# Optimization experiments

Measured on AMD Instinct MI355X. Metric: run time of the kernel, lower is better.

Reference implementation:

```python
import math
import jax, jax.numpy as jnp
from jax import lax

D_MODEL = 1024
BATCH = 8
SEQ = 2048
DEPTH = 1
DEC_BATCH = 32
DEC_SEQ = 32
PAST_LEN = 4096

CHUNK = 64
Q_BLOCK = 128
D_INNER = 2 * D_MODEL
SSM_HEAD_DIM = 64
SSM_HEADS = D_INNER // SSM_HEAD_DIM
SSM_GROUPS = 8
HEADS_PER_GROUP = SSM_HEADS // SSM_GROUPS
SSM_STATE = 128
CONV_WIDTH = 4
CONV_DIM = D_INNER + 2 * SSM_GROUPS * SSM_STATE
MLA_HEADS = 16
QK_NOPE = 128
QK_ROPE = 64
V_HEAD = 128
Q_RANK = 512
KV_RANK = 512
ROPE_THETA = 10000.0
ATTN_SCALE = (QK_NOPE + QK_ROPE) ** -0.5
D_FF = 4 * D_MODEL
RMS_EPS = 1e-6
LN_EPS = 1e-5
ALPHA = (2 * DEPTH) ** 0.25
BETA = (8 * DEPTH) ** -0.25
IN_SPLITS = [2 * D_MODEL,
             2 * D_MODEL + D_INNER,
             2 * D_MODEL + D_INNER + CONV_DIM,
             2 * D_MODEL + D_INNER + CONV_DIM + SSM_HEADS,
             2 * D_MODEL + D_INNER + CONV_DIM + SSM_HEADS + Q_RANK]
IN_COLS = 2 * D_MODEL + D_INNER + CONV_DIM + SSM_HEADS + Q_RANK + KV_RANK + QK_ROPE


def _rmsnorm(t):
    tf = t.astype(jnp.float32)
    return (tf * lax.rsqrt(jnp.mean(tf * tf, axis=-1, keepdims=True) + RMS_EPS)).astype(t.dtype)


def _layernorm(t, g, b):
    tf = t.astype(jnp.float32)
    mu = jnp.mean(tf, axis=-1, keepdims=True)
    var = jnp.mean(jnp.square(tf - mu), axis=-1, keepdims=True)
    return ((tf - mu) * lax.rsqrt(var + LN_EPS)).astype(t.dtype) * g + b


def _rope(t, pos):
    inv = ROPE_THETA ** (-jnp.arange(0, QK_ROPE, 2, dtype=jnp.float32) / QK_ROPE)
    ang = pos.astype(jnp.float32)[:, None] * inv[None, :]
    cos = jnp.cos(ang)[None, :, None, :].astype(t.dtype)
    sin = jnp.sin(ang)[None, :, None, :].astype(t.dtype)
    t1, t2 = jnp.split(t, 2, axis=-1)
    return jnp.concatenate([t1 * cos - t2 * sin, t1 * sin + t2 * cos], axis=-1)


def _causal_conv(xbc, conv_state, conv_w, conv_b):
    L = xbc.shape[1]
    xp = jnp.concatenate([conv_state, xbc], axis=1)
    out = conv_b + sum(xp[:, k:k + L] * conv_w[k] for k in range(CONV_WIDTH))
    return jax.nn.silu(out), xp[:, L:]


def _ssd(xh, dt, a, bm, cm, s0, chunk):
    bsz, L = xh.shape[:2]
    nc = L // chunk

    def blocks(t):
        return jnp.moveaxis(t.reshape(bsz, nc, chunk, *t.shape[2:]), 1, 0)

    causal = jnp.tril(jnp.ones((chunk, chunk), dtype=bool))[None, :, :, None, None]

    def step(s, inp):
        xc, dtc, bc, cc = inp
        dtype = xc.dtype
        acum = jnp.cumsum((dtc * a).astype(jnp.float32), axis=1)
        seg = jnp.where(causal, acum[:, :, None] - acum[:, None, :], -jnp.inf)
        xdt = xc * dtc[..., None]
        cb = jnp.einsum('bign,bjgn->bijg', cc, bc)
        y = jnp.einsum('bijg,bijgr,bjgrp->bigrp', cb, jnp.exp(seg).astype(dtype), xdt)
        y = y + jnp.einsum('bign,bgrpn->bigrp', cc, s) * jnp.exp(acum).astype(dtype)[..., None]
        w_end = jnp.exp(acum[:, -1:] - acum).astype(dtype)
        s_new = (s * jnp.exp(acum[:, -1]).astype(dtype)[..., None, None]
                 + jnp.einsum('bjgr,bjgn,bjgrp->bgrpn', w_end, bc, xdt))
        return s_new.astype(s.dtype), y

    s_fin, ys = lax.scan(step, s0, (blocks(xh), blocks(dt), blocks(bm), blocks(cm)))
    return jnp.moveaxis(ys, 0, 1).reshape(xh.shape), s_fin


def _mla_attend(q_nope, q_pe, ckv, kpe, w_uk, w_uv, q_pos, k_pos):
    q_lat = jnp.einsum('bqhd,chd->bqhc', q_nope, w_uk)
    s = (jnp.einsum('bqhc,bkc->bhqk', q_lat, ckv)
         + jnp.einsum('bqhr,bkr->bhqk', q_pe, kpe)).astype(jnp.float32) * ATTN_SCALE
    mask = (k_pos[None, :] // CHUNK) <= (q_pos[:, None] // CHUNK)
    p = jax.nn.softmax(jnp.where(mask[None, None], s, -jnp.inf), axis=-1).astype(ckv.dtype)
    o_lat = jnp.einsum('bhqk,bkc->bqhc', p, ckv)
    return jnp.einsum('bqhc,chv->bqhv', o_lat, w_uv)


def _layer(x, pos0, lp, past):
    bsz, L, _ = x.shape
    dtype = x.dtype
    proj = x @ lp['w_in']
    gate_pre, z, xbc, dt_raw, q_a, kv_a = jnp.split(proj, IN_SPLITS, axis=-1)
    g_ssm, g_mla = jnp.split(jax.nn.sigmoid(gate_pre + lp['b_gate']), 2, axis=-1)
    pos = pos0 + jnp.arange(L, dtype=jnp.int32)

    if past is None:
        conv_state = jnp.zeros((bsz, CONV_WIDTH - 1, CONV_DIM), dtype)
        s0 = jnp.zeros((bsz, SSM_GROUPS, HEADS_PER_GROUP, SSM_HEAD_DIM, SSM_STATE), dtype)
        chunk = CHUNK
    else:
        conv_state = past['conv']
        s0 = past['ssm'].reshape(bsz, SSM_GROUPS, HEADS_PER_GROUP, SSM_HEAD_DIM, SSM_STATE)
        chunk = L
    xbc, conv_new = _causal_conv(xbc, conv_state, lp['conv_w'], lp['conv_b'])
    xs, bm, cm = jnp.split(xbc, [D_INNER, D_INNER + SSM_GROUPS * SSM_STATE], axis=-1)
    xh = xs.reshape(bsz, L, SSM_GROUPS, HEADS_PER_GROUP, SSM_HEAD_DIM)
    bm = bm.reshape(bsz, L, SSM_GROUPS, SSM_STATE)
    cm = cm.reshape(bsz, L, SSM_GROUPS, SSM_STATE)
    dt = jax.nn.softplus(dt_raw + lp['dt_bias']).reshape(bsz, L, SSM_GROUPS, HEADS_PER_GROUP)
    a = -jnp.exp(lp['a_log']).reshape(SSM_GROUPS, HEADS_PER_GROUP)
    yh, s_fin = _ssd(xh, dt, a, bm, cm, s0, chunk)
    yh = yh + xh * lp['d_skip'].reshape(SSM_GROUPS, HEADS_PER_GROUP, 1)
    yg = (yh.reshape(bsz, L, D_INNER) * jax.nn.silu(z)).reshape(bsz, L, SSM_GROUPS, D_INNER // SSM_GROUPS)
    yg = _rmsnorm(yg).reshape(bsz, L, D_INNER) * lp['ssm_norm_g']
    y_ssm = yg @ lp['w_ssm_proj']

    q = ((_rmsnorm(q_a) * lp['q_norm_g']) @ lp['w_q_b']).reshape(bsz, L, MLA_HEADS, QK_NOPE + QK_ROPE)
    q_nope, q_pe = jnp.split(q, [QK_NOPE], axis=-1)
    q_pe = _rope(q_pe, pos)
    ckv, kpe = jnp.split(kv_a, [KV_RANK], axis=-1)
    ckv = _rmsnorm(ckv) * lp['kv_norm_g']
    kpe = _rope(kpe[:, :, None, :], pos)[:, :, 0, :]
    if past is None:
        def block(i):
            q0 = i * Q_BLOCK
            return _mla_attend(lax.dynamic_slice_in_dim(q_nope, q0, Q_BLOCK, axis=1),
                               lax.dynamic_slice_in_dim(q_pe, q0, Q_BLOCK, axis=1),
                               ckv, kpe, lp['w_uk'], lp['w_uv'],
                               q0 + jnp.arange(Q_BLOCK, dtype=jnp.int32), pos)
        o = lax.map(block, jnp.arange(L // Q_BLOCK, dtype=jnp.int32))
        o = jnp.moveaxis(o, 0, 1).reshape(bsz, L, MLA_HEADS * V_HEAD)
    else:
        ckv_all = jnp.concatenate([past['ckv'], ckv], axis=1)
        kpe_all = jnp.concatenate([past['kpe'], kpe], axis=1)
        k_pos = jnp.arange(ckv_all.shape[1], dtype=jnp.int32)
        o = _mla_attend(q_nope, q_pe, ckv_all, kpe_all, lp['w_uk'], lp['w_uv'], pos, k_pos)
        o = o.reshape(bsz, L, MLA_HEADS * V_HEAD)
    y_mla = o @ lp['w_mla_proj']

    mix = (g_ssm * y_ssm + g_mla * y_mla) @ lp['w_out']
    h = _layernorm(ALPHA * x + mix, lp['ln1_g'], lp['ln1_b'])
    ff = jnp.square(jax.nn.relu(h @ lp['w_up'])) @ lp['w_down']
    y = _layernorm(ALPHA * h + ff, lp['ln2_g'], lp['ln2_b'])
    s_fin = s_fin.reshape(bsz, SSM_HEADS, SSM_HEAD_DIM, SSM_STATE)
    return y, ckv, kpe, s_fin, conv_new


def setup_inputs(seed: int = 0) -> dict:
    key = jax.random.key(seed)
    ks = jax.random.split(key, 32)
    f32 = jnp.float32
    nrm = lambda k, shape, s: jax.random.normal(k, shape, f32) * s
    dt0 = jnp.exp(jax.random.uniform(ks[8], (DEPTH, SSM_HEADS), f32) * (math.log(0.1) - math.log(0.001)) + math.log(0.001))
    return {
        'x_prompt': nrm(ks[0], (BATCH, SEQ, D_MODEL), 1.0),
        'x_sample': nrm(ks[1], (DEC_BATCH, DEC_SEQ, D_MODEL), 1.0),
        'cache_ckv': nrm(ks[2], (DEPTH, DEC_BATCH, PAST_LEN, KV_RANK), 1.0),
        'cache_kpe': nrm(ks[3], (DEPTH, DEC_BATCH, PAST_LEN, QK_ROPE), 1.0),
        'state_ssm': nrm(ks[4], (DEPTH, DEC_BATCH, SSM_HEADS, SSM_HEAD_DIM, SSM_STATE), 0.5),
        'state_conv': nrm(ks[5], (DEPTH, DEC_BATCH, CONV_WIDTH - 1, CONV_DIM), 1.0),
        'w_in': nrm(ks[6], (DEPTH, D_MODEL, IN_COLS), D_MODEL ** -0.5),
        'b_gate': nrm(ks[7], (DEPTH, 2 * D_MODEL), 0.02),
        'conv_w': nrm(ks[9], (DEPTH, CONV_WIDTH, CONV_DIM), CONV_WIDTH ** -0.5),
        'conv_b': nrm(ks[10], (DEPTH, CONV_DIM), 0.02),
        'dt_bias': dt0 + jnp.log(-jnp.expm1(-dt0)),
        'a_log': jnp.log(jax.random.uniform(ks[11], (DEPTH, SSM_HEADS), f32, 1.0, 16.0)),
        'd_skip': 1.0 + nrm(ks[12], (DEPTH, SSM_HEADS), 0.02),
        'ssm_norm_g': 1.0 + nrm(ks[13], (DEPTH, D_INNER), 0.02),
        'w_ssm_proj': nrm(ks[14], (DEPTH, D_INNER, D_MODEL), BETA * D_INNER ** -0.5),
        'q_norm_g': 1.0 + nrm(ks[15], (DEPTH, Q_RANK), 0.02),
        'w_q_b': nrm(ks[16], (DEPTH, Q_RANK, MLA_HEADS * (QK_NOPE + QK_ROPE)), Q_RANK ** -0.5),
        'kv_norm_g': 1.0 + nrm(ks[17], (DEPTH, KV_RANK), 0.02),
        'w_uk': nrm(ks[18], (DEPTH, KV_RANK, MLA_HEADS, QK_NOPE), KV_RANK ** -0.5),
        'w_uv': nrm(ks[19], (DEPTH, KV_RANK, MLA_HEADS, V_HEAD), BETA * KV_RANK ** -0.5),
        'w_mla_proj': nrm(ks[20], (DEPTH, MLA_HEADS * V_HEAD, D_MODEL), BETA * (MLA_HEADS * V_HEAD) ** -0.5),
        'w_out': nrm(ks[21], (DEPTH, D_MODEL, D_MODEL), BETA * D_MODEL ** -0.5),
        'ln1_g': 1.0 + nrm(ks[22], (DEPTH, D_MODEL), 0.02),
        'ln1_b': nrm(ks[23], (DEPTH, D_MODEL), 0.02),
        'w_up': nrm(ks[24], (DEPTH, D_MODEL, D_FF), BETA * D_MODEL ** -0.5),
        'w_down': nrm(ks[25], (DEPTH, D_FF, D_MODEL), BETA * D_FF ** -0.5),
        'ln2_g': 1.0 + nrm(ks[26], (DEPTH, D_MODEL), 0.02),
        'ln2_b': nrm(ks[27], (DEPTH, D_MODEL), 0.02),
    }


def reference(x_prompt, x_sample, cache_ckv, cache_kpe, state_ssm, state_conv,
              w_in, b_gate, conv_w, conv_b, dt_bias, a_log, d_skip, ssm_norm_g, w_ssm_proj,
              q_norm_g, w_q_b, kv_norm_g, w_uk, w_uv, w_mla_proj, w_out,
              ln1_g, ln1_b, w_up, w_down, ln2_g, ln2_b):
    yp, ys = x_prompt, x_sample
    st_p, st_s = [], []
    for i in range(DEPTH):
        lp = dict(w_in=w_in[i], b_gate=b_gate[i], conv_w=conv_w[i], conv_b=conv_b[i],
                  dt_bias=dt_bias[i], a_log=a_log[i], d_skip=d_skip[i], ssm_norm_g=ssm_norm_g[i],
                  w_ssm_proj=w_ssm_proj[i], q_norm_g=q_norm_g[i], w_q_b=w_q_b[i],
                  kv_norm_g=kv_norm_g[i], w_uk=w_uk[i], w_uv=w_uv[i], w_mla_proj=w_mla_proj[i],
# ... rest of the reference not shown
```

## Files before the change

kernel.hip:

```cpp
#include <hip/hip_runtime.h>
#include <cstdio>
#include <cstdint>

#ifndef MK_PER_PHASE
#define MK_PER_PHASE 0
#endif

#ifndef DIAG_REP
#define DIAG_REP 0
#endif
#ifndef DIAG_DUP_G1
#define DIAG_DUP_G1 1
#define DIAG_DUP_G2 1
#define DIAG_DUP_SSD 1
#define DIAG_DUP_ATT 0
#endif
#define NREP(k) (((DIAG_REP >> (k)) & 1) ? 2 : 1)
#define LAS __attribute__((address_space(3)))
#define GAS __attribute__((address_space(1)))
typedef unsigned short bf16_t;
typedef short bf16x8 __attribute__((ext_vector_type(8)));
typedef float f32x4 __attribute__((ext_vector_type(4)));
typedef float f32x2 __attribute__((ext_vector_type(2)));
typedef unsigned u32x4 __attribute__((ext_vector_type(4)));
// ... 581 lines not shown
        }
        LAS const float* sc = (LAS const float*)(lds + L_SCAL);
        const f32x4 acum_i = *(LAS const f32x4*)(sc + 64 + 16 * it + 4 * g);
        {
#pragma unroll
            for (int t2 = 0; t2 < 2; ++t2) { const int j = 16 * (2 * half + t2) + c16; const float acj = sc[64 + j], dtj = sc[j];
#pragma unroll
                for (int r = 0; r < 4; ++r) { const int i = 16 * it + 4 * g + r; const float v = (j <= i) ? acc1[t2][r] * __expf(acum_i[r] - acj) * dtj : 0.f;
                    *(LAS bf16_t*)(lds + L_MM + i * SX + j * 2) = (bf16_t)f2bf(v); } }
        }
        {
            const float dec = sc[192];
            bf16x8 xa[2];
#pragma unroll
            for (int ks = 0; ks < 2; ++ks) xa[ks] = *(LAS const bf16x8*)(lds + L_XS + (16 * it + c16) * SX + (32 * ks + 8 * g) * 2);
#pragma unroll
            for (int nt = 0; nt < 4; ++nt) { f32x4 a4 = st[nt] * dec; const int n0 = 16 * (4 * half + nt);
#pragma unroll
                for (int ks = 0; ks < 2; ++ks) {
                    LAS const unsigned char* tp = lds + L_BN + (32 * ks + 8 * g + (c16 >> 2)) * SC + (n0 + 4 * (c16 & 3)) * 2;
                    const v4i16 lo = tr16(tp), hi = tr16(tp + 4 * SC);
                    const bf16x8 bfr = (bf16x8){lo[0], lo[1], lo[2], lo[3], hi[0], hi[1], hi[2], hi[3]};
                    a4 = __builtin_amdgcn_mfma_f32_16x16x32_bf16(xa[ks], bfr, a4, 0, 0, 0);
                }
                st[nt] = a4; }
        }
        __syncthreads();
        {
            bf16x8 ma[2];
#pragma unroll
            for (int ks = 0; ks < 2; ++ks) ma[ks] = *(LAS const bf16x8*)(lds + L_MM + (16 * it + c16) * SX + (32 * ks + 8 * g) * 2);
            float ea[4];
#pragma unroll
            for (int r = 0; r < 4; ++r) ea[r] = __expf(acum_i[r]);
            float ss[4] = {0.f, 0.f, 0.f, 0.f};
#pragma unroll
            for (int t2 = 0; t2 < 2; ++t2) { const int p = 16 * (2 * half + t2) + c16;
                f32x4 y = (f32x4){acc3[t2][0] * ea[0], acc3[t2][1] * ea[1], acc3[t2][2] * ea[2], acc3[t2][3] * ea[3]};
#pragma unroll
                for (int ks = 0; ks < 2; ++ks) { const bf16x8 xfr = *(LAS const bf16x8*)(lds + L_XT + p * SX + (32 * ks + 8 * g) * 2);
                    y = __builtin_amdgcn_mfma_f32_16x16x32_bf16(ma[ks], xfr, y, 0, 0, 0); }
                const u32x2 xi = *(LAS const u32x2*)(lds + L_XT + p * SX + (16 * it + 4 * g) * 2);
                const float xv[4] = {bflo(xi.x), bfhi(xi.x), bflo(xi.y), bfhi(xi.y)};
#pragma unroll
                for (int r = 0; r < 4; ++r) { const float yy = (y[r] + d_h * xv[r]) * siluf_(bf2f(zc[t2][r])); ss[r] += yy * yy;
                    *(LAS bf16_t*)(lds + L_YO + (16 * it + 4 * g + r) * SX + p * 2) = (bf16_t)f2bf(yy); }
            }
#pragma unroll
            for (int r = 0; r < 4; ++r) { float v = ss[r]; v += __shfl_xor(v, 1); v += __shfl_xor(v, 2); v += __shfl_xor(v, 4); v += __shfl_xor(v, 8); ss[r] = v; }
            if (c16 == 0) *(LAS f32x4*)(lds + L_SCAL + 1024 + half * 256 + (16 * it + 4 * g) * 4) = (f32x4){ss[0], ss[1], ss[2], ss[3]};
#pragma unroll
            for (int nt = 0; nt < 4; ++nt)
#pragma unroll
                for (int r = 0; r < 4; ++r) *(LAS bf16_t*)(lds + L_SB + (16 * it + 4 * g + r) * SC + (16 * (4 * half + nt) + c16) * 2) = (bf16_t)f2bf(st[nt][r]);
        }
        __syncthreads();
        {
            const int row = tid >> 3, pc8 = tid & 7;
            if (row < nvalid) { const u32x4 v = *(LAS const u32x4*)(lds + L_YO + row * SX + pc8 * 16);
                *(u32x4*)((bf16_t*)(ws + WS_YZ) + (r0 + row) * 2048 + h * 64 + pc8 * 8) = v; }
            if (tid < nvalid) { LAS const float* pp = (LAS const float*)(lds + L_SCAL + 1024); ((float*)(ws + WS_SSQ))[(r0 + tid) * 32 + h] = pp[tid] + pp[64 + tid]; }
        }
    }
    {
        float* so = sample ? F.out + O_SSMS + ((size_t)(bb * 32 + h) * 64) * 128 : F.out + O_SSMP + ((size_t)(bb * 32 + h) * 64) * 128;
#pragma unroll
        for (int nt = 0; nt < 4; ++nt)
#pragma unroll
            for (int r = 0; r < 4; ++r) so[(size_t)(16 * it + 4 * g + r) * 128 + 16 * (4 * half + nt) + c16] = st[nt][r];
    }
    __syncthreads();
}


namespace att {
typedef float f32x16 __attribute__((ext_vector_type(16)));
typedef short v4i16 __attribute__((ext_vector_type(4)));
__device__ __forceinline__ v4i16 tr16(LAS const unsigned char* p) { return __builtin_amdgcn_ds_read_tr16_b64_v4i16((LAS v4i16*)p); }
constexpr float QSCALE = 0.07216878364870322f * 1.4426950408889634f;
constexpr int PK_STR = 400, PV_STR = 320, PK_BYTES = 64 * PK_STR, PV_BYTES = 64 * PV_STR, PBUF = PK_BYTES + PV_BYTES;
static_assert(2 * PBUF <= LDSCTL_OFF, "prompt attention LDS");
constexpr int SK_STR = 1040, SK_MAIN = 32 * SK_STR, SK_TAIL = 32 * 128, SK_BUF = SK_MAIN + SK_TAIL;
constexpr int SQ_STR = 528, SQ_WAVE = 16 * SQ_STR, SQ_OFF = 2 * SK_BUF;
static_assert(SQ_OFF + 8 * SQ_WAVE <= LDSCTL_OFF, "sample attention LDS");
__device__ __forceinline__ unsigned pkbf(float lo, float hi) { return pg8::cvt_pk_bf16(lo, hi); }
}

__device__ __forceinline__ void attn_prompt_unit(Frame& F, int b, int h, int qb) {
    using namespace att;
    LAS unsigned char* lds = F.lds; unsigned char* ws = F.ws;
    int tid_o = F.tid; asm volatile("" : "+v"(tid_o));
    const int tid = tid_o, lane = tid & 63, w = F.wave, r32 = lane & 31, hi = lane >> 5, i16 = lane & 15, gi = lane >> 4;
    const bf16_t* qg = (const bf16_t*)(ws + WS_Q); const bf16_t* kn = (const bf16_t*)(ws + WS_KN); const bf16_t* vv = (const bf16_t*)(ws + WS_V); const bf16_t* kpe = (const bf16_t*)(ws + WS_KPER);
    const float* ct = (const float*)(ws + WS_ROPE); const float* st = ct + 2080 * 32;
    const size_t rowb = (size_t)b * SEQ;
    const int NT = 4 * qb + 4, my_last = 4 * qb + (w >> 1);
    bf16x8 qf[12];
    {
        const int pos = 256 * qb + 32 * w + r32; const bf16_t* qrow = qg + (rowb + pos) * 3072 + h * 192 + 8 * hi;
#pragma unroll
        for (int ks = 0; ks < 8; ++ks) { const u32x4 v = *(const u32x4*)(qrow + 16 * ks); u32x4 o;
#pragma unroll
            for (int e = 0; e < 4; ++e) o[e] = pkbf(bflo(v[e]) * QSCALE, bfhi(v[e]) * QSCALE);
            qf[ks] = __builtin_bit_cast(bf16x8, o); }
#pragma unroll
        for (int kp = 0; kp < 2; ++kp) {
            const u32x4 v1 = *(const u32x4*)(qrow + 128 + 16 * kp), v2 = *(const u32x4*)(qrow + 160 + 16 * kp);
            const float* cp = ct + pos * 32 + 16 * kp + 8 * hi; const float* sp = st + pos * 32 + 16 * kp + 8 * hi;
            const f32x4 c0 = *(const f32x4*)cp, c1 = *(const f32x4*)(cp + 4), s0 = *(const f32x4*)sp, s1 = *(const f32x4*)(sp + 4);
            float t1[8], t2[8], o1[8], o2[8];
#pragma unroll
            for (int e = 0; e < 4; ++e) { t1[2 * e] = bflo(v1[e]); t1[2 * e + 1] = bfhi(v1[e]); t2[2 * e] = bflo(v2[e]); t2[2 * e + 1] = bfhi(v2[e]); }
#pragma unroll
            for (int e = 0; e < 8; ++e) { const float c = (e < 4) ? c0[e & 3] : c1[e & 3], sn = (e < 4) ? s0[e & 3] : s1[e & 3];
                o1[e] = (t1[e] * c - t2[e] * sn) * QSCALE; o2[e] = (t1[e] * sn + t2[e] * c) * QSCALE; }
            qf[8 + kp] = __builtin_bit_cast(bf16x8, (u32x4){pkbf(o1[0], o1[1]), pkbf(o1[2], o1[3]), pkbf(o1[4], o1[5]), pkbf(o1[6], o1[7])});
            qf[10 + kp] = __builtin_bit_cast(bf16x8, (u32x4){pkbf(o2[0], o2[1]), pkbf(o2[2], o2[3]), pkbf(o2[4], o2[5]), pkbf(o2[6], o2[7])});
        }
    }
    f32x16 oT[4];
#pragma unroll
    for (int d = 0; d < 4; ++d)
#pragma unroll
        for (int r = 0; r < 16; ++r) oT[d][r] = 0.f;
    float m_run = -INFINITY, l_run = 0.f;
    u32x4 pk[3], pv[2];
    auto gload = [&](int t) {
        const size_t r0 = rowb + (size_t)t * 64;
#pragma unroll
        for (int i = 0; i < 3; ++i) { const int idx = tid + 512 * i, row = idx / 24, pc = idx % 24;
            pk[i] = (pc < 16) ? *(const u32x4*)(kn + (r0 + row) * 2048 + h * 128 + pc * 8) : *(const u32x4*)(kpe + (r0 + row) * 64 + (pc - 16) * 8); }
#pragma unroll
        for (int i = 0; i < 2; ++i) { const int idx = tid + 512 * i, row = idx >> 4, pc = idx & 15; pv[i] = *(const u32x4*)(vv + (r0 + row) * 2048 + h * 128 + pc * 8); }
    };
    auto lstore = [&](int buf) {
        LAS unsigned char* kb = lds + buf * PBUF; LAS unsigned char* vb = kb + PK_BYTES;
#pragma unroll
        for (int i = 0; i < 3; ++i) { const int idx = tid + 512 * i, row = idx / 24, pc = idx % 24; *(LAS u32x4*)(kb + row * PK_STR + pc * 16) = pk[i]; }
#pragma unroll
        for (int i = 0; i < 2; ++i) { const int idx = tid + 512 * i, row = idx >> 4, pc = idx & 15; *(LAS u32x4*)(vb + row * PV_STR + pc * 16) = pv[i]; }
    };
    __syncthreads();
    gload(0); lstore(0);
    __syncthreads();
    for (int t = 0; t < NT; ++t) {
        if (t + 1 < NT) gload(t + 1);
        if (t <= my_last) {
            LAS const unsigned char* kb = lds + (t & 1) * PBUF; LAS const unsigned char* vb = kb + PK_BYTES;
#pragma unroll
            for (int T = 0; T < 2; ++T) {
                f32x16 sT;
#pragma unroll
                for (int r = 0; r < 16; ++r) sT[r] = 0.f;
#pragma unroll
                for (int ks = 0; ks < 12; ++ks) { const bf16x8 kf = *(LAS const bf16x8*)(kb + (32 * T + r32) * PK_STR + (16 * ks + 8 * hi) * 2);
                    sT = __builtin_amdgcn_mfma_f32_32x32x16_bf16(kf, qf[ks], sT, 0, 0, 0);
                    if ((ks & 3) == 3) __builtin_amdgcn_sched_barrier(0); }
                float mt = sT[0];
#pragma unroll
                for (int r = 1; r < 16; ++r) mt = fmaxf(mt, sT[r]);
                mt = fmaxf(mt, __shfl_xor(mt, 32));
                if (__any(mt > m_run + 8.0f)) {
                    const float m_new = fmaxf(m_run, mt); const float alpha = __builtin_amdgcn_exp2f(m_run - m_new); m_run = m_new; l_run *= alpha;
#pragma unroll
                    for (int d = 0; d < 4; ++d)
#pragma unroll
                        for (int r = 0; r < 16; ++r) oT[d][r] *= alpha;
                }
                float ps = 0.f;
#pragma unroll
                for (int r = 0; r < 16; ++r) { const float p = __builtin_amdgcn_exp2f(sT[r] - m_run); sT[r] = p; ps += p; }
                l_run += ps;
                bf16x8 pf[2];
#pragma unroll
                for (int sp = 0; sp < 2; ++sp) pf[sp] = __builtin_bit_cast(bf16x8, (u32x4){pkbf(sT[8 * sp], sT[8 * sp + 1]), pkbf(sT[8 * sp + 2], sT[8 * sp + 3]), pkbf(sT[8 * sp + 4], sT[8 * sp + 5]), pkbf(sT[8 * sp + 6], sT[8 * sp + 7])});
                __builtin_amdgcn_sched_barrier(0);
#pragma unroll
                for (int d = 0; d < 4; ++d) {
#pragma unroll
                    for (int sp = 0; sp < 2; ++sp) {
                        LAS const unsigned char* tp = vb + (32 * T + 16 * sp + 4 * hi + (i16 >> 2)) * PV_STR + (32 * d + 16 * (gi & 1) + 4 * (i16 & 3)) * 2;
                        const v4i16 lo = tr16(tp), hh = tr16(tp + 8 * PV_STR);
                        const bf16x8 vf = (bf16x8){lo[0], lo[1], lo[2], lo[3], hh[0], hh[1], hh[2], hh[3]};
                        oT[d] = __builtin_amdgcn_mfma_f32_32x32x16_bf16(vf, pf[sp], oT[d], 0, 0, 0);
                    }
                    __builtin_amdgcn_sched_barrier(0);
                }
            }
        }
        if (t + 1 < NT) lstore((t + 1) & 1);
        __syncthreads();
    }
    l_run += __shfl_xor(l_run, 32);
    const float rl = 1.0f / l_run;
    bf16_t* orow = (bf16_t*)(ws + WS_O) + (rowb + 256 * qb + 32 * w + r32) * 2048 + h * 128 + 4 * hi;
#pragma unroll
    for (int d = 0; d < 4; ++d)
#pragma unroll
        for (int u = 0; u < 4; ++u) *(u32x2*)(orow + 32 * d + 8 * u) = (u32x2){pkbf(oT[d][4 * u] * rl, oT[d][4 * u + 1] * rl), pkbf(oT[d][4 * u + 2] * rl, oT[d][4 * u + 3] * rl)};
}

__device__ __forceinline__ void attn_sample_item(Frame& F, int b, int rg) {
    using namespace att;
    LAS unsigned char* lds = F.lds; unsigned char* ws = F.ws;
    int tid_o = F.tid; asm volatile("" : "+v"(tid_o));
    const int tid = tid_o, lane = tid & 63, w = F.wave, c16 = lane & 15, g = lane >> 4;
    const int hh = 4 * rg + (w >> 1), q0 = 16 * (w & 1);
    const bf16_t* cache = (const bf16_t*)(ws + WS_CACHE) + (size_t)b * KVLEN * 576;
    const float* ct = (const float*)(ws + WS_ROPE); const float* st = ct + 2080 * 32;
    __syncthreads();
    bf16x8 qf[10];
    {
        const int qrow = b * 32 + q0 + c16; const bf16_t* ql = (const bf16_t*)(ws + WS_QLAT) + (size_t)qrow * 8192 + hh * 512 + 8 * g;
        LAS unsigned char* qd = lds + SQ_OFF + w * SQ_WAVE + c16 * SQ_STR + 16 * g;
#pragma unroll
        for (int ks = 0; ks < 16; ++ks) { const u32x4 v = *(const u32x4*)(ql + 32 * ks); u32x4 o;
#pragma unroll
            for (int e = 0; e < 4; ++e) o[e] = pkbf(bflo(v[e]) * QSCALE, bfhi(v[e]) * QSCALE);
            if (ks < 10) qf[ks] = __builtin_bit_cast(bf16x8, o); else *(LAS u32x4*)(qd + (ks - 10) * 64) = o; }
        const bf16_t* qp = (const bf16_t*)(ws + WS_Q) + (size_t)(MP + qrow) * 3072 + hh * 192 + 128 + 8 * g;
        const u32x4 v1 = *(const u32x4*)qp, v2 = *(const u32x4*)(qp + 32);
        const int pidx = 2048 + q0 + c16; const float* cp = ct + pidx * 32 + 8 * g; const float* sp = st + pidx * 32 + 8 * g;
        const f32x4 c0 = *(const f32x4*)cp, c1 = *(const f32x4*)(cp + 4), s0 = *(const f32x4*)sp, s1 = *(const f32x4*)(sp + 4);
        float t1[8], t2[8], o1[8], o2[8];
#pragma unroll
        for (int e = 0; e < 4; ++e) { t1[2 * e] = bflo(v1[e]); t1[2 * e + 1] = bfhi(v1[e]); t2[2 * e] = bflo(v2[e]); t2[2 * e + 1] = bfhi(v2[e]); }
#pragma unroll
        for (int e = 0; e < 8; ++e) { const float c = (e < 4) ? c0[e & 3] : c1[e & 3], sn = (e < 4) ? s0[e & 3] : s1[e & 3];
            o1[e] = (t1[e] * c - t2[e] * sn) * QSCALE; o2[e] = (t1[e] * sn + t2[e] * c) * QSCALE; }
        *(LAS u32x4*)(qd + 6 * 64) = (u32x4){pkbf(o1[0], o1[1]), pkbf(o1[2], o1[3]), pkbf(o1[4], o1[5]), pkbf(o1[6], o1[7])};
        *(LAS u32x4*)(qd + 7 * 64) = (u32x4){pkbf(o2[0], o2[1]), pkbf(o2[2], o2[3]), pkbf(o2[4], o2[5]), pkbf(o2[6], o2[7])};
    }
    f32x4 oT[32];
#pragma unroll
    for (int c = 0; c < 32; ++c) oT[c] = (f32x4){0.f, 0.f, 0.f, 0.f};
    float m_run = -INFINITY, l_run = 0.f;
    auto dma = [&](int t, int buf) {
        const bf16_t* src = cache + (size_t)t * 32 * 576;
#pragma unroll
        for (int i = 0; i < 5; ++i) { const int p = w + 8 * i;
            if (p < 32) __builtin_amdgcn_global_load_lds((const unsigned*)(src + (size_t)p * 576 + lane * 8), (LAS unsigned*)(lds + buf * SK_BUF + p * SK_STR), 16, 0, 0);
            else if (p < 36) __builtin_amdgcn_global_load_lds((const unsigned*)(src + (size_t)(8 * (p - 32) + (lane >> 3)) * 576 + 512 + (lane & 7) * 8), (LAS unsigned*)(lds + buf * SK_BUF + SK_MAIN + (p - 32) * 1024), 16, 0, 0); }
    };
    constexpr int NT = KVLEN / 32;
    dma(0, 0);
    __syncthreads();
    for (int t = 0; t < NT; ++t) {
        if (t + 1 < NT) dma(t + 1, (t + 1) & 1);
        LAS const unsigned char* kb = lds + (t & 1) * SK_BUF;
        f32x4 sT[2];
#pragma unroll
        for (int T = 0; T < 2; ++T) { f32x4 a = (f32x4){0.f, 0.f, 0.f, 0.f};
#pragma unroll
            for (int ks = 0; ks < 18; ++ks) {
                const bf16x8 kf = (ks < 16) ? *(LAS const bf16x8*)(kb + (16 * T + c16) * SK_STR + (32 * ks + 8 * g) * 2) : *(LAS const bf16x8*)(kb + SK_MAIN + (16 * T + c16) * 128 + (32 * (ks - 16) + 8 * g) * 2);
                const bf16x8 qq = (ks < 10) ? qf[ks < 10 ? ks : 0] : *(LAS const bf16x8*)(lds + SQ_OFF + w * SQ_WAVE + c16 * SQ_STR + 16 * g + (ks - 10) * 64);
                a = __builtin_amdgcn_mfma_f32_16x16x32_bf16(kf, qq, a, 0, 0, 0);
                if ((ks % 6) == 5) __builtin_amdgcn_sched_barrier(0);
            }
            sT[T] = a; }
        float mt = fmaxf(fmaxf(fmaxf(sT[0][0], sT[0][1]), fmaxf(sT[0][2], sT[0][3])), fmaxf(fmaxf(sT[1][0], sT[1][1]), fmaxf(sT[1][2], sT[1][3])));
        mt = fmaxf(mt, __shfl_xor(mt, 16)); mt = fmaxf(mt, __shfl_xor(mt, 32));
        if (__any(mt > m_run + 8.0f)) {
            const float m_new = fmaxf(m_run, mt); const float alpha = __builtin_amdgcn_exp2f(m_run - m_new); m_run = m_new; l_run *= alpha;
#pragma unroll
            for (int c = 0; c < 32; ++c) oT[c] = oT[c] * alpha;
        }
        float p[8];
#pragma unroll
        for (int T = 0; T < 2; ++T)
#pragma unroll
            for (int r = 0; r < 4; ++r) { p[4 * T + r] = __builtin_amdgcn_exp2f(sT[T][r] - m_run); l_run += p[4 * T + r]; }
        const bf16x8 pf = __builtin_bit_cast(bf16x8, (u32x4){pkbf(p[0], p[1]), pkbf(p[2], p[3]), pkbf(p[4], p[5]), pkbf(p[6], p[7])});
#pragma unroll
        for (int c = 0; c < 32; ++c) {
            LAS const unsigned char* tp = kb + (4 * g + (c16 >> 2)) * SK_STR + (16 * c + 4 * (c16 & 3)) * 2;
            const v4i16 lo = tr16(tp), hv = tr16(tp + 16 * SK_STR);
            const bf16x8 vf = (bf16x8){lo[0], lo[1], lo[2], lo[3], hv[0], hv[1], hv[2], hv[3]};
            oT[c] = __builtin_amdgcn_mfma_f32_16x16x32_bf16(vf, pf, oT[c], 0, 0, 0);
            if ((c & 3) == 3) __builtin_amdgcn_sched_barrier(0);
        }
        __syncthreads();
    }
    l_run += __shfl_xor(l_run, 16); l_run += __shfl_xor(l_run, 32);
    const float rl = 1.0f / l_run;
    bf16x8 of[16];
#pragma unroll
    for (int kb2 = 0; kb2 < 16; ++kb2) { const f32x4 a = oT[2 * kb2] * rl, c2 = oT[2 * kb2 + 1] * rl;
        of[kb2] = __builtin_bit_cast(bf16x8, (u32x4){pkbf(a[0], a[1]), pkbf(a[2], a[3]), pkbf(c2[0], c2[1]), pkbf(c2[2], c2[3])}); }
    const bf16_t* wuv = (const bf16_t*)(ws + WS_WUV) + (size_t)(hh * 128 + c16) * 512 + 4 * g;
    bf16_t* orow = (bf16_t*)(ws + WS_O) + (size_t)(MP + b * 32 + q0 + c16) * 2048 + hh * 128 + 4 * g;
#pragma unroll 2
    for (int vt = 0; vt < 8; ++vt) { f32x4 a = (f32x4){0.f, 0.f, 0.f, 0.f};
#pragma unroll
        for (int kb2 = 0; kb2 < 16; ++kb2) { const u32x2 w0 = *(const u32x2*)(wuv + (size_t)vt * 16 * 512 + 32 * kb2), w1 = *(const u32x2*)(wuv + (size_t)vt * 16 * 512 + 32 * kb2 + 16);
            a = __builtin_amdgcn_mfma_f32_16x16x32_bf16(__builtin_bit_cast(bf16x8, (u32x4){w0.x, w0.y, w1.x, w1.y}), of[kb2], a, 0, 0, 0); }
        *(u32x2*)(orow + 16 * vt) = (u32x2){pkbf(a[0], a[1]), pkbf(a[2], a[3])}; }
}


struct MixOrder {
    const char *A0, *B0, *A1, *B1; int G, c;
    __device__ __forceinline__ bool next(int i, pg8::Unit& u) const {
        const int idx = (i >> 1) * G + c; if (idx >= (M / 256) * 4) return false;
        u.pm = idx >> 2; u.pn = idx & 3; u.seg = i & 1;
        u.a = ((i & 1) ? A1 : A0) + (size_t)u.pm * 256 * 2048 * 2; u.b = ((i & 1) ? B1 : B0) + (size_t)u.pn * 256 * 2048 * 2; return true;
    }
};
struct EpiMix {
    static constexpr bool PERM = true;
    const bf16_t* gates; const float* bgate; float* t1; bf16_t* uo;
    __device__ __forceinline__ void operator()(const f32x4 (&acc)[2][2][4][2], const pg8::Unit& u, int wr, int wc, int fr, int fq) const {
        const int row0 = u.pm * 256 + wr * 64 + fr, col0 = u.pn * 256 + wc * 32 + 8 * fq, gofs = u.seg ? 1024 : 0;
#pragma unroll
        for (int bj = 0; bj < 2; ++bj) { const int col = col0 + bj * 128;
            const f32x4 bg0 = *(const f32x4*)(bgate + gofs + col), bg1 = *(const f32x4*)(bgate + gofs + col + 4);
#pragma unroll
            for (int ai = 0; ai < 2; ++ai)
#pragma unroll
                for (int m = 0; m < 4; ++m) { const size_t row = (size_t)(row0 + ai * 128 + m * 16);
                    const u32x4 gv = *(const u32x4*)(gates + row * 2048 + gofs + col);
                    const f32x4 a0 = acc[ai][bj][m][0], a1 = acc[ai][bj][m][1];
                    f32x4 r0, r1;
                    r0[0] = sigmoidf_(bflo(gv[0]) + bg0[0]) * a0[0]; r0[1] = sigmoidf_(bfhi(gv[0]) + bg0[1]) * a0[1]; r0[2] = sigmoidf_(bflo(gv[1]) + bg0[2]) * a0[2]; r0[3] = sigmoidf_(bfhi(gv[1]) + bg0[3]) * a0[3];
                    r1[0] = sigmoidf_(bflo(gv[2]) + bg1[0]) * a1[0]; r1[1] = sigmoidf_(bfhi(gv[2]) + bg1[1]) * a1[1]; r1[2] = sigmoidf_(bflo(gv[3]) + bg1[2]) * a1[2]; r1[3] = sigmoidf_(bfhi(gv[3]) + bg1[3]) * a1[3];
                    float* tp = t1 + row * 1024 + col;
                    if (u.seg == 0) { *(f32x4*)tp = r0; *(f32x4*)(tp + 4) = r1; }
                    else { const f32x4 p0 = *(const f32x4*)tp, p1 = *(const f32x4*)(tp + 4); r0 = r0 + p0; r1 = r1 + p1;
                        *(u32x4*)(uo + row * 1024 + col) = (u32x4){pg8::cvt_pk_bf16(r0[0], r0[1]), pg8::cvt_pk_bf16(r0[2], r0[3]), pg8::cvt_pk_bf16(r1[0], r1[1]), pg8::cvt_pk_bf16(r1[2], r1[3])}; } } }
    }
};
template <int MODE> struct EpiRes {
    static constexpr bool PERM = true;
    const float* res0; const float* res1; float* out;
    __device__ __forceinline__ void operator()(const f32x4 (&acc)[2][2][4][2], const pg8::Unit& u, int wr, int wc, int fr, int fq) const {
        const int row0 = u.pm * 256 + wr * 64 + fr, col0 = u.pn * 256 + wc * 32 + 8 * fq;
#pragma unroll
        for (int ai = 0; ai < 2; ++ai)
#pragma unroll
            for (int m = 0; m < 4; ++m) { const int row = row0 + ai * 128 + m * 16;
                const float* rp = (MODE == 0 && row >= MP) ? res1 + (size_t)(row - MP) * 1024 : res0 + (size_t)row * 1024;
#pragma unroll
                for (int bj = 0; bj < 2; ++bj) { const int col = col0 + bj * 128;
                    const f32x4 x0 = *(const f32x4*)(rp + col), x1 = *(const f32x4*)(rp + col + 4);
                    *(f32x4*)(out + (size_t)row * 1024 + col) = x0 * ALPHA + acc[ai][bj][m][0]; *(f32x4*)(out + (size_t)row * 1024 + col + 4) = x1 * ALPHA + acc[ai][bj][m][1]; } }
    }
};
struct EpiRelu2 {
    static constexpr bool PERM = true;
    bf16_t* out;
    __device__ __forceinline__ void operator()(const f32x4 (&acc)[2][2][4][2], const pg8::Unit& u, int wr, int wc, int fr, int fq) const {
        bf16_t* p = out + (size_t)(u.pm * 256 + wr * 64 + fr) * 4096 + u.pn * 256 + wc * 32 + 8 * fq;
#pragma unroll
        for (int ai = 0; ai < 2; ++ai)
#pragma unroll
            for (int m = 0; m < 4; ++m)
#pragma unroll
                for (int bj = 0; bj < 2; ++bj) { f32x4 v0 = acc[ai][bj][m][0], v1 = acc[ai][bj][m][1];
#pragma unroll
                    for (int e = 0; e < 4; ++e) { const float a = fmaxf(v0[e], 0.f), b = fmaxf(v1[e], 0.f); v0[e] = a * a; v1[e] = b * b; }
                    *(u32x4*)(p + (size_t)(ai * 128 + m * 16) * 4096 + bj * 128) = (u32x4){pg8::cvt_pk_bf16(v0[0], v0[1]), pg8::cvt_pk_bf16(v0[2], v0[3]), pg8::cvt_pk_bf16(v1[0], v1[1]), pg8::cvt_pk_bf16(v1[2], v1[3])}; }
    }
};
template <bool FINAL> __device__ __forceinline__ void ln_rows(Frame& F, const float* src, const float* gam, const float* bet, float* dstf, bf16_t* dstb) {
    const int gw = F.vcu * NWAVES + F.wave, NGW = F.G * NWAVES, lane = F.lane;
    f32x4 gg[4], bb[4];
#pragma unroll
    for (int j = 0; j < 4; ++j) { gg[j] = *(const f32x4*)(gam + 4 * lane + 256 * j); bb[j] = *(const f32x4*)(bet + 4 * lane + 256 * j); }
    for (int m = gw; m < M; m += NGW) {
        const float* r = src + (size_t)m * 1024; f32x4 v[4]; float s = 0.f;
#pragma unroll
        for (int j = 0; j < 4; ++j) { v[j] = *(const f32x4*)(r + 4 * lane + 256 * j); s += (v[j].x + v[j].y) + (v[j].z + v[j].w); }
        const float mean = wave_sum(s) * (1.f / 1024.f); float s2 = 0.f;
#pragma unroll
        for (int j = 0; j < 4; ++j) { v[j] = v[j] - mean; s2 += (v[j].x * v[j].x + v[j].y * v[j].y) + (v[j].z * v[j].z + v[j].w * v[j].w); }
        const float rstd = 1.f / sqrtf(wave_sum(s2) * (1.f / 1024.f) + LN_EPS);
        float* of = FINAL ? ((m < MP) ? F.out + O_YP + (size_t)m * 1024 : F.out + O_YS + (size_t)(m - MP) * 1024) : dstf + (size_t)m * 1024;
#pragma unroll
        for (int j = 0; j < 4; ++j) { const f32x4 o = v[j] * rstd * gg[j] + bb[j]; *(f32x4*)(of + 4 * lane + 256 * j) = o;
            if (!FINAL) *(u32x2*)(dstb + (size_t)m * 1024 + 4 * lane + 256 * j) = (u32x2){pk2(o.x, o.y), pk2(o.z, o.w)}; }
    }
}
__device__ __forceinline__ void yz_norm_item(Frame& F, const float* gain, int pm) {
    const int lane = F.lane; unsigned char* ws = F.ws;
    for (int rr = F.wave; rr < 256; rr += NWAVES) {
        const size_t row = (size_t)pm * 256 + rr; bf16_t* p = (bf16_t*)(ws + WS_YZ) + row * 2048; const float* sq = (const float*)(ws + WS_SSQ) + row * 32;
#pragma unroll
        for (int i = 0; i < 4; ++i) { const int ch = lane * 8 + 512 * i, grp = ch >> 8;
            const f32x4 q4 = *(const f32x4*)(sq + 4 * grp); const float rs = 1.0f / sqrtf(((q4.x + q4.y) + (q4.z + q4.w)) * (1.0f / 256.0f) + RMS_EPS);
            const u32x4 v = *(const u32x4*)(p + ch); const f32x4 g0 = *(const f32x4*)(gain + ch), g1 = *(const f32x4*)(gain + ch + 4);
            *(u32x4*)(p + ch) = (u32x4){pk2(bflo(v[0]) * rs * g0[0], bfhi(v[0]) * rs * g0[1]), pk2(bflo(v[1]) * rs * g0[2], bfhi(v[1]) * rs * g0[3]),
                                        pk2(bflo(v[2]) * rs * g1[0], bfhi(v[2]) * rs * g1[1]), pk2(bflo(v[3]) * rs * g1[2], bfhi(v[3]) * rs * g1[3])}; }
    }
}

constexpr int N_PHASES = 11;
__global__ void __launch_bounds__(NTHREADS, 2) fwd_kernel(Args args) {
    extern __shared__ __attribute__((aligned(16))) unsigned char lds_raw[];
    Frame F;
    F.lds = (LAS unsigned char*)lds_raw;
    F.tid = threadIdx.x; F.lane = F.tid & 63; F.wave = __builtin_amdgcn_readfirstlane(F.tid >> 6);
    F.G = gridDim.x; { const int bx = blockIdx.x; F.vcu = (F.G % 8 == 0) ? (bx % 8) * (F.G / 8) + bx / 8 : bx; }
    F.ws = args.ws; F.out = args.out;
    unsigned* ctl = (unsigned*)(args.ws + WS_CTL);
    volatile LAS unsigned* MISC = (volatile LAS unsigned*)(F.lds + MISC_OFF);
    for (int u = F.tid; u < (LDS_BYTES - LDSCTL_OFF) / 4; u += NTHREADS) ((LAS unsigned*)(F.lds + LDSCTL_OFF))[u] = 0u;
    __syncthreads();
    XcdBarrier bar; bar.bar = ctl + CW_BAR; bar.x = 0; bar.st = nullptr;
#if !MK_PER_PHASE
    bar = xcd_barrier_post(ctl + CW_BAR, MISC + 8);
#define GRID_BAR() xcd_barrier(bar)
#else
#define GRID_BAR() do {} while (0)
#endif
    const int lo = args.ph_lo, hi = args.ph_hi;
#define IN(k) (lo <= (k) && (k) < hi)
#define BOTH(k) (IN(k) && IN((k) + 1))

    if (IN(0)) { for (int rep = 0; rep < NREP(0); ++rep) { p0_prologue(F, args); if (BOTH(0)) GRID_BAR(); } }
    if (IN(1)) {
        unsigned char* ws = args.ws;
        {
            pg8::SegOrder S; S.nseg = 1; S.G = F.G; S.c = (int)blockIdx.x; S.dup = 1;
            S.s[0] = pg8::Seg{(const char*)(ws + WS_XB), (const char*)(ws + WS_WIN), M / 256, NPROJ / 256, 0, (M / 256) * (NPROJ / 256), (size_t)256 * 1024 * 2, (size_t)256 * 1024 * 2};
            S.total = S.s[0].count; S.dup = DIAG_DUP_G1;
            EpiProj E{ws, args.out};
            pg8::gemm_phase<EpiProj, pg8::SegOrder>(F.lds, 1024, 1024, 1024, S, E);
        }
        {
            pg8::WqlOrder S{(const char*)(ws + WS_WUKB), (const char*)(ws + WS_BQL), F.G, (int)blockIdx.x};
            bf16_t* wq = (bf16_t*)(ws + WS_WQL); EpiStore E{wq, wq, wq, wq, 512, 512, 512, 512};
            pg8::gemm_phase<EpiStore, pg8::WqlOrder>(F.lds, 256, 2048, 256, S, E);
        }
        if (BOTH(1)) GRID_BAR();
    }
    if (IN(2)) { p1b_rows(F, args);
        if (BOTH(2)) GRID_BAR(); }
    if (IN(3)) {
        unsigned char* ws = args.ws;
        for (int item = F.vcu; item < 1280 + (DIAG_DUP_SSD == 2 ? 1280 : DIAG_DUP_SSD == 3 ? 256 : DIAG_DUP_SSD == 4 ? 1024 : 0); item += F.G) ssd_item(F, args, item < 1280 ? item : (DIAG_DUP_SSD == 4 ? item - 1024 : item - 1280));
        {
            pg8::SegOrder S; S.nseg = 4; S.G = F.G; S.c = (int)blockIdx.x; S.dup = DIAG_DUP_G2;
            const size_t pt = (size_t)256 * 512 * 2;
            S.s[0] = pg8::Seg{(const char*)(ws + WS_QAN), (const char*)(ws + WS_WQ), M / 256, 12, 0, (M / 256) * 12, pt, pt};
            S.s[1] = pg8::Seg{(const char*)(ws + WS_CKVN), (const char*)(ws + WS_WUK), MP / 256, 8, 816, 512, pt, pt};
            S.s[2] = pg8::Seg{(const char*)(ws + WS_CKVN), (const char*)(ws + WS_WUV), MP / 256, 8, 1328, 512, pt, pt};
            S.s[3] = pg8::Seg{(const char*)(ws + WS_QAN) + (size_t)MP * 512 * 2, (const char*)(ws + WS_WQL), MS / 256, 32, 1840, 128, pt, pt};
            S.total = 1968;
            EpiStore E{(bf16_t*)(ws + WS_Q), (bf16_t*)(ws + WS_KN), (bf16_t*)(ws + WS_V), (bf16_t*)(ws + WS_QLAT), 3072, 2048, 2048, 8192};
            pg8::gemm_phase<EpiStore, pg8::SegOrder>(F.lds, 512, 512, 512, S, E);
        }
        if (BOTH(3)) GRID_BAR();
    }
    if (IN(4)) for (int rep = 0; rep < NREP(4); ++rep) {
        const int NITEMS = 128 + 1024 + (rep ? 0 : M / 256) + (DIAG_DUP_ATT == 1 ? 1152 : DIAG_DUP_ATT == 2 ? 1024 : DIAG_DUP_ATT == 3 ? 128 : 0);
        for (;;) {
            __syncthreads();
            if (F.tid == 0) MISC[0] = __hip_atomic_fetch_add(ctl + CW_QUEUE + 64 * rep, 1u, __ATOMIC_RELAXED, __HIP_MEMORY_SCOPE_AGENT);
            __syncthreads();
            int item = (int)MISC[0];
            if (item >= NITEMS) break;
            if (item >= 1220) item -= (DIAG_DUP_ATT == 2 ? 1220 - 128 : 1220);
            if (item < 128) attn_sample_item(F, item >> 2, item & 3);
            else if (item < 1152) { const int j = item - 128, qb = 7 - (j >> 7), bh = j & 127; attn_prompt_unit(F, bh >> 4, bh & 15, qb); }
            else yz_norm_item(F, args.in[13], item - 1152);
        }
        if (BOTH(4)) GRID_BAR();
    }
    if (IN(5)) for (int rep = 0; rep < NREP(5); ++rep) {
        unsigned char* ws = args.ws;
        MixOrder S{(const char*)(ws + WS_YZ), (const char*)(ws + WS_WSSM), (const char*)(ws + WS_O), (const char*)(ws + WS_WMLA), F.G, (int)blockIdx.x};
        EpiMix E{(const bf16_t*)(ws + WS_G), args.in[7], (float*)(ws + WS_T1), (bf16_t*)(ws + WS_U)};
        pg8::gemm_phase<EpiMix, MixOrder>(F.lds, 2048, 2048, 2048, S, E);
        if (BOTH(5)) GRID_BAR();
    }
    if (IN(6)) for (int rep = 0; rep < NREP(6); ++rep) {
        unsigned char* ws = args.ws;
        pg8::SegOrder S; S.nseg = 1; S.G = F.G; S.c = (int)blockIdx.x; S.dup = 1;
        S.s[0] = pg8::Seg{(const char*)(ws + WS_U), (const char*)(ws + WS_WOUT), M / 256, 4, 0, (M / 256) * 4, (size_t)256 * 1024 * 2, (size_t)256 * 1024 * 2}; S.total = S.s[0].count;
        EpiRes<0> E{args.in[0], args.in[1], (float*)(ws + WS_HF)};
        pg8::gemm_phase<EpiRes<0>, pg8::SegOrder>(F.lds, 1024, 1024, 1024, S, E);
        if (BOTH(6)) GRID_BAR();
    }
    if (IN(7)) { ln_rows<false>(F, (const float*)(args.ws + WS_HF), args.in[22], args.in[23], (float*)(args.ws + WS_HF), (bf16_t*)(args.ws + WS_HB)); if (BOTH(7)) GRID_BAR(); }
    if (IN(8)) for (int rep = 0; rep < NREP(8); ++rep) {
        unsigned char* ws = args.ws;
        pg8::SegOrder S; S.nseg = 1; S.G = F.G; S.c = (int)blockIdx.x; S.dup = 1;
        S.s[0] = pg8::Seg{(const char*)(ws + WS_HB), (const char*)(ws + WS_WUP), M / 256, 16, 0, (M / 256) * 16, (size_t)256 * 1024 * 2, (size_t)256 * 1024 * 2}; S.total = S.s[0].count;
        EpiRelu2 E{(bf16_t*)(ws + WS_A1)};
        pg8::gemm_phase<EpiRelu2, pg8::SegOrder>(F.lds, 1024, 1024, 1024, S, E);
        if (BOTH(8)) GRID_BAR();
    }
    if (IN(9)) for (int rep = 0; rep < NREP(9); ++rep) {
        unsigned char* ws = args.ws;
        pg8::SegOrder S; S.nseg = 1; S.G = F.G; S.c = (int)blockIdx.x; S.dup = 1;
        S.s[0] = pg8::Seg{(const char*)(ws + WS_A1), (const char*)(ws + WS_WDOWN), M / 256, 4, 0, (M / 256) * 4, (size_t)256 * 4096 * 2, (size_t)256 * 4096 * 2}; S.total = S.s[0].count;
        EpiRes<1> E{(const float*)(ws + WS_HF), nullptr, (float*)(ws + WS_V2)};
        pg8::gemm_phase<EpiRes<1>, pg8::SegOrder>(F.lds, 4096, 4096, 4096, S, E);
        if (BOTH(9)) GRID_BAR();
    }
    if (IN(10)) { ln_rows<true>(F, (const float*)(args.ws + WS_V2), args.in[26], args.in[27], nullptr, nullptr); }
#undef IN
#undef BOTH
}

extern "C" void kernel_launch(void* const* d_in, const int* in_sizes, int n_in, void* d_out, int out_size, void* d_ws, size_t ws_size, hipStream_t stream) {
    static int grid = 0;
    if (grid == 0) {
        int dev = 0, cus = 0;
        if (hipGetDevice(&dev) != hipSuccess || hipDeviceGetAttribute(&cus, hipDeviceAttributeMultiprocessorCount, dev) != hipSuccess) { fprintf(stderr, "kernel_launch: device query failed\n"); grid = -1; return; }
        if (hipFuncSetAttribute((const void*)fwd_kernel, hipFuncAttributeMaxDynamicSharedMemorySize, LDS_BYTES) != hipSuccess) { fprintf(stderr, "kernel_launch: hipFuncSetAttribute failed\n"); grid = -1; return; }
        int per_cu = 0;
        (void)hipOccupancyMaxActiveBlocksPerMultiprocessor(&per_cu, (const void*)fwd_kernel, NTHREADS, LDS_BYTES);
        (void)hipGetLastError();
        if (ws_size < WS_END) { fprintf(stderr, "kernel_launch: workspace too small (%zu < %zu)\n", ws_size, (size_t)WS_END); grid = -1; return; }
        grid = cus;
    }
    if (grid < 0) return;
    (void)hipMemsetAsync((char*)d_ws + WS_CTL, 0, CTL_ZERO_BYTES, stream);
    Args a{};
    for (int i = 0; i < 28; ++i) a.in[i] = (const float*)d_in[i];
    a.out = (float*)d_out; a.ws = (unsigned char*)d_ws;
#if MK_PER_PHASE
    for (int p = 0; p < N_PHASES; ++p) { a.ph_lo = p; a.ph_hi = p + 1; hipLaunchKernelGGL(fwd_kernel, dim3(grid), dim3(NTHREADS), LDS_BYTES, stream, a); }
#else
    a.ph_lo = 0; a.ph_hi = N_PHASES; hipLaunchKernelGGL(fwd_kernel, dim3(grid), dim3(NTHREADS), LDS_BYTES, stream, a);
#endif
}
```

Baseline: 2.239 ms.

## Split-K small-tile GEMM for decode rows in mix, out and down projections

The 1024 decode-sample rows (past MP) no longer go through the 256x256 tiled GEMM phases in the mix, w_out and w_down stages. They now use a new 64x64 tile routine that splits K across the 8 waves and reduces the partial sums through LDS. The aim is to spread the small decode GEMM over more blocks (256 tiles) and fix tail imbalance from the large tiles. In exchange, each tile reloads its A and B operands straight from global memory with no LDS staging, and pays two extra block syncs plus an LDS reduction per tile.

```diff
diff --git a/kernel.hip b/kernel.hip
--- a/kernel.hip
+++ b/kernel.hip
@@ -907,7 +907,7 @@
 struct MixOrder {
     const char *A0, *B0, *A1, *B1; int G, c;
     __device__ __forceinline__ bool next(int i, pg8::Unit& u) const {
-        const int idx = (i >> 1) * G + c; if (idx >= (M / 256) * 4) return false;
+        const int idx = (i >> 1) * G + c; if (idx >= (MP / 256) * 4) return false;
         u.pm = idx >> 2; u.pn = idx & 3; u.seg = i & 1;
         u.a = ((i & 1) ? A1 : A0) + (size_t)u.pm * 256 * 2048 * 2; u.b = ((i & 1) ? B1 : B0) + (size_t)u.pn * 256 * 2048 * 2; return true;
     }
@@ -997,6 +997,48 @@
             *(u32x4*)(p + ch) = (u32x4){pk2(bflo(v[0]) * rs * g0[0], bfhi(v[0]) * rs * g0[1]), pk2(bflo(v[1]) * rs * g0[2], bfhi(v[1]) * rs * g0[3]),
                                         pk2(bflo(v[2]) * rs * g1[0], bfhi(v[2]) * rs * g1[1]), pk2(bflo(v[3]) * rs * g1[2], bfhi(v[3]) * rs * g1[3])}; }
     }
+}
+
+
+__device__ __forceinline__ void sgemm_tile(Frame& F, const bf16_t* a0, int lda, const bf16_t* b0, int ldb, int K, float (&v)[8]) {
+    int tid_o = F.tid; asm volatile("" : "+v"(tid_o));
+    const int tid = tid_o, lane = tid & 63, w = F.wave, c16 = lane & 15, g = lane >> 4;
+    const int kw = K >> 3, nks = kw >> 5;
+    const bf16_t* ap = a0 + (size_t)c16 * lda + w * kw + 8 * g;
+    const bf16_t* bp = b0 + (size_t)c16 * ldb + w * kw + 8 * g;
+    f32x4 acc[4][4];
+#pragma unroll
+    for (int i = 0; i < 4; ++i)
+#pragma unroll
+        for (int j = 0; j < 4; ++j) acc[i][j] = (f32x4){0.f, 0.f, 0.f, 0.f};
+    bf16x8 af[4], bfr[4], an[4], bn[4];
+#pragma unroll
+    for (int i = 0; i < 4; ++i) { af[i] = *(const bf16x8*)(ap + (size_t)i * 16 * lda); bfr[i] = *(const bf16x8*)(bp + (size_t)i * 16 * ldb); }
+    for (int ks = 0; ks < nks; ++ks) {
+        const int kn = (ks + 1 < nks) ? (ks + 1) * 32 : ks * 32;
+#pragma unroll
+        for (int i = 0; i < 4; ++i) { an[i] = *(const bf16x8*)(ap + (size_t)i * 16 * lda + kn); bn[i] = *(const bf16x8*)(bp + (size_t)i * 16 * ldb + kn); }
+#pragma unroll
+        for (int i = 0; i < 4; ++i)
+#pragma unroll
+            for (int j = 0; j < 4; ++j) acc[i][j] = __builtin_amdgcn_mfma_f32_16x16x32_bf16(af[i], bfr[j], acc[i][j], 0, 0, 0);
+#pragma unroll
+        for (int i = 0; i < 4; ++i) { af[i] = an[i]; bfr[i] = bn[i]; }
+    }
+    __syncthreads();
+    LAS float* slab = (LAS float*)(F.lds + w * 16384);
+#pragma unroll
+    for (int i = 0; i < 4; ++i)
+#pragma unroll
+        for (int j = 0; j < 4; ++j)
+#pragma unroll
+            for (int r = 0; r < 4; ++r) slab[(16 * i + 4 * g + r) * 64 + 16 * j + c16] = acc[i][j][r];
+    __syncthreads();
+    const int row = tid >> 3, c8 = tid & 7;
+    f32x4 s0 = (f32x4){0.f, 0.f, 0.f, 0.f}, s1 = s0;
+#pragma unroll
+    for (int ww = 0; ww < 8; ++ww) { LAS const float* p = (LAS const float*)(F.lds + ww * 16384) + row * 64 + c8 * 8; s0 = s0 + *(LAS const f32x4*)p; s1 = s1 + *(LAS const f32x4*)(p + 4); }
+    v[0] = s0[0]; v[1] = s0[1]; v[2] = s0[2]; v[3] = s0[3]; v[4] = s1[0]; v[5] = s1[1]; v[6] = s1[2]; v[7] = s1[3];
 }
 
 constexpr int N_PHASES = 11;
@@ -1077,14 +1119,37 @@
         MixOrder S{(const char*)(ws + WS_YZ), (const char*)(ws + WS_WSSM), (const char*)(ws + WS_O), (const char*)(ws + WS_WMLA), F.G, (int)blockIdx.x};
         EpiMix E{(const bf16_t*)(ws + WS_G), args.in[7], (float*)(ws + WS_T1), (bf16_t*)(ws + WS_U)};
         pg8::gemm_phase<EpiMix, MixOrder>(F.lds, 2048, 2048, 2048, S, E);
+        for (int tile = F.vcu; tile < 256; tile += F.G) {
+            const int rt = tile >> 4, ctile = tile & 15, row = MP + rt * 64 + (F.tid >> 3), col = ctile * 64 + (F.tid & 7) * 8;
+            const bf16_t* gp = (const bf16_t*)(ws + WS_G) + (size_t)row * 2048 + col; const float* bg = args.in[7] + col;
+            float v[8], r1[8];
+            sgemm_tile(F, (const bf16_t*)(ws + WS_YZ) + (size_t)(MP + rt * 64) * 2048, 2048, (const bf16_t*)(ws + WS_WSSM) + (size_t)(ctile * 64) * 2048, 2048, 2048, v);
+            { const u32x4 gv = *(const u32x4*)gp;
+#pragma unroll
+              for (int e = 0; e < 8; ++e) { const float gg = (e & 1) ? bfhi(gv[e >> 1]) : bflo(gv[e >> 1]); r1[e] = sigmoidf_(gg + bg[e]) * v[e]; } }
+            sgemm_tile(F, (const bf16_t*)(ws + WS_O) + (size_t)(MP + rt * 64) * 2048, 2048, (const bf16_t*)(ws + WS_WMLA) + (size_t)(ctile * 64) * 2048, 2048, 2048, v);
+            { const u32x4 gv = *(const u32x4*)(gp + 1024);
+#pragma unroll
+              for (int e = 0; e < 8; ++e) { const float gg = (e & 1) ? bfhi(gv[e >> 1]) : bflo(gv[e >> 1]); r1[e] += sigmoidf_(gg + bg[1024 + e]) * v[e]; } }
+            *(u32x4*)((bf16_t*)(ws + WS_U) + (size_t)row * 1024 + col) = (u32x4){pk2(r1[0], r1[1]), pk2(r1[2], r1[3]), pk2(r1[4], r1[5]), pk2(r1[6], r1[7])};
+        }
         if (BOTH(5)) GRID_BAR();
     }
     if (IN(6)) for (int rep = 0; rep < NREP(6); ++rep) {
         unsigned char* ws = args.ws;
         pg8::SegOrder S; S.nseg = 1; S.G = F.G; S.c = (int)blockIdx.x; S.dup = 1;
-        S.s[0] = pg8::Seg{(const char*)(ws + WS_U), (const char*)(ws + WS_WOUT), M / 256, 4, 0, (M / 256) * 4, (size_t)256 * 1024 * 2, (size_t)256 * 1024 * 2}; S.total = S.s[0].count;
+        S.s[0] = pg8::Seg{(const char*)(ws + WS_U), (const char*)(ws + WS_WOUT), MP / 256, 4, 0, (MP / 256) * 4, (size_t)256 * 1024 * 2, (size_t)256 * 1024 * 2}; S.total = S.s[0].count;
         EpiRes<0> E{args.in[0], args.in[1], (float*)(ws + WS_HF)};
         pg8::gemm_phase<EpiRes<0>, pg8::SegOrder>(F.lds, 1024, 1024, 1024, S, E);
+        for (int tile = F.vcu; tile < 256; tile += F.G) {
+            const int rt = tile >> 4, ctile = tile & 15, row = MP + rt * 64 + (F.tid >> 3), col = ctile * 64 + (F.tid & 7) * 8;
+            float v[8];
+            sgemm_tile(F, (const bf16_t*)(ws + WS_U) + (size_t)(MP + rt * 64) * 1024, 1024, (const bf16_t*)(ws + WS_WOUT) + (size_t)(ctile * 64) * 1024, 1024, 1024, v);
+            const float* xr = args.in[1] + (size_t)(row - MP) * 1024 + col; const f32x4 x0 = *(const f32x4*)xr, x1 = *(const f32x4*)(xr + 4);
+            float* op = (float*)(ws + WS_HF) + (size_t)row * 1024 + col;
+            *(f32x4*)op = (f32x4){x0[0] * ALPHA + v[0], x0[1] * ALPHA + v[1], x0[2] * ALPHA + v[2], x0[3] * ALPHA + v[3]};
+            *(f32x4*)(op + 4) = (f32x4){x1[0] * ALPHA + v[4], x1[1] * ALPHA + v[5], x1[2] * ALPHA + v[6], x1[3] * ALPHA + v[7]};
+        }
         if (BOTH(6)) GRID_BAR();
     }
     if (IN(7)) { ln_rows<false>(F, (const float*)(args.ws + WS_HF), args.in[22], args.in[23], (float*)(args.ws + WS_HF), (bf16_t*)(args.ws + WS_HB)); if (BOTH(7)) GRID_BAR(); }
@@ -1099,9 +1164,18 @@
     if (IN(9)) for (int rep = 0; rep < NREP(9); ++rep) {
         unsigned char* ws = args.ws;
         pg8::SegOrder S; S.nseg = 1; S.G = F.G; S.c = (int)blockIdx.x; S.dup = 1;
-        S.s[0] = pg8::Seg{(const char*)(ws + WS_A1), (const char*)(ws + WS_WDOWN), M / 256, 4, 0, (M / 256) * 4, (size_t)256 * 4096 * 2, (size_t)256 * 4096 * 2}; S.total = S.s[0].count;
+        S.s[0] = pg8::Seg{(const char*)(ws + WS_A1), (const char*)(ws + WS_WDOWN), MP / 256, 4, 0, (MP / 256) * 4, (size_t)256 * 4096 * 2, (size_t)256 * 4096 * 2}; S.total = S.s[0].count;
         EpiRes<1> E{(const float*)(ws + WS_HF), nullptr, (float*)(ws + WS_V2)};
         pg8::gemm_phase<EpiRes<1>, pg8::SegOrder>(F.lds, 4096, 4096, 4096, S, E);
+        for (int tile = F.vcu; tile < 256; tile += F.G) {
+            const int rt = tile >> 4, ctile = tile & 15, row = MP + rt * 64 + (F.tid >> 3), col = ctile * 64 + (F.tid & 7) * 8;
+            float v[8];
+            sgemm_tile(F, (const bf16_t*)(ws + WS_A1) + (size_t)(MP + rt * 64) * 4096, 4096, (const bf16_t*)(ws + WS_WDOWN) + (size_t)(ctile * 64) * 4096, 4096, 4096, v);
+            const float* xr = (const float*)(ws + WS_HF) + (size_t)row * 1024 + col; const f32x4 x0 = *(const f32x4*)xr, x1 = *(const f32x4*)(xr + 4);
+            float* op = (float*)(ws + WS_V2) + (size_t)row * 1024 + col;
+            *(f32x4*)op = (f32x4){x0[0] * ALPHA + v[0], x0[1] * ALPHA + v[1], x0[2] * ALPHA + v[2], x0[3] * ALPHA + v[3]};
+            *(f32x4*)(op + 4) = (f32x4){x1[0] * ALPHA + v[4], x1[1] * ALPHA + v[5], x1[2] * ALPHA + v[6], x1[3] * ALPHA + v[7]};
+        }
         if (BOTH(9)) GRID_BAR();
     }
     if (IN(10)) { ln_rows<true>(F, (const float*)(args.ws + WS_V2), args.in[26], args.in[27], nullptr, nullptr); }
```

After: 2.123 ms. 5.2% less time.
